# Kernel optimization log

Hardware: AMD Instinct MI355X
Metric: run time of the kernel (lower is better)

## Reference

```python
"""Hybrid decoder trunk: DEPTH layers of [adaLN-modulated RMSNorm -> parallel (dilated sliding-window attention | Mamba-2 SSD) branches merged by per-channel sigmoid gates -> output projection] and [adaLN-modulated RMSNorm -> SwiGLU FFN], then a final RMSNorm.

Inputs:  x (BATCH, SEQ, D_MODEL) float32, c (BATCH, D_MODEL) float32 conditioning vector, plus parameters.
Output:  (BATCH, SEQ, D_MODEL).
All token mixing is causal.
"""
import math
import jax, jax.numpy as jnp
from jax import lax
import numpy as np

D_MODEL = 2048
BATCH = 4
SEQ = 4096
DEPTH = 2

DILATED_GROUPS = ((128, 1), (512, 4), (2048, 16))
N_ATTN_GROUPS = len(DILATED_GROUPS)
HEADS_PER_GROUP = 4
HEAD_DIM = 128
N_ATTN_HEADS = N_ATTN_GROUPS * HEADS_PER_GROUP
QKV_W = N_ATTN_HEADS * HEAD_DIM
ATTN_OUT = HEADS_PER_GROUP * HEAD_DIM
REL_BUCKETS = 32
REL_MAX_DIST = 2048
D_INNER = 2 * D_MODEL
SSM_HEAD_DIM = 64
SSM_HEADS = D_INNER // SSM_HEAD_DIM
SSM_GROUPS = 8
D_STATE = 128
CONV_K = 4
CHUNK = 128
CONV_DIM = D_INNER + 2 * SSM_GROUPS * D_STATE
D_FF = ((8 * D_MODEL // 3 + 255) // 256) * 256
SPLITS = (QKV_W, QKV_W, QKV_W, D_INNER, CONV_DIM, SSM_HEADS, D_MODEL, D_MODEL)
N_IN = sum(SPLITS)
EPS = 1e-6


def rmsnorm(x, w):
    x32 = x.astype(jnp.float32)
    y = x32 * lax.rsqrt(jnp.mean(x32 * x32, axis=-1, keepdims=True) + EPS)
    return (y * w.astype(jnp.float32)).astype(x.dtype)


def t5_bucket(dist):
    """Unidirectional T5 bucket of a non-negative token distance."""
    exact = REL_BUCKETS // 2
    n = jnp.maximum(dist, 1).astype(jnp.float32)
    large = exact + (jnp.log(n / exact) / math.log(REL_MAX_DIST / exact)
                     * (REL_BUCKETS - exact)).astype(jnp.int32)
    large = jnp.minimum(large, REL_BUCKETS - 1)
    return jnp.where(dist < exact, dist, large)


def dilated_window_attention(q, k, v, bias_table, window, dilation):
    """Causal dilated sliding window: query t attends keys t - j*dilation, j = 0..window/dilation.
    Keys are gathered by stride (positions grouped by residue mod dilation), then a banded
    block pattern is swept over each residue subsequence.
    q, k, v: (B, S, Hg, Dh); bias_table: (REL_BUCKETS, Hg).
    Returns normalised output (B, S, Hg, Dh) and log softmax denominator (B, S, Hg)."""
    B, S, Hg, Dh = q.shape
    blk = window // dilation
    unit = blk * dilation
    Sp = -(-S // unit) * unit
    L = Sp // dilation
    nb = L // blk

    def to_blocks(t):
        t = jnp.pad(t, ((0, 0), (0, Sp - S), (0, 0), (0, 0)))
        t = t.reshape(B, L, dilation, Hg, Dh).transpose(0, 2, 1, 3, 4)
        return t.reshape(B, dilation, nb, blk, Hg, Dh)

    qb, kb, vb = to_blocks(q), to_blocks(k), to_blocks(v)

    def with_prev(t):
        prev = jnp.pad(t[:, :, :-1], ((0, 0), (0, 0), (1, 0), (0, 0), (0, 0), (0, 0)))
        return jnp.concatenate([prev, t], axis=3)

    kk, vv = with_prev(kb), with_prev(vb)
    logits = jnp.einsum('brnqhd,brnkhd->brnhqk', qb, kk).astype(jnp.float32) / math.sqrt(Dh)

    qi = jnp.arange(blk)[:, None]
    kj = jnp.arange(2 * blk)[None, :]
    steps = blk + qi - kj
    band = (steps >= 0) & (steps <= blk)
    first = (jnp.arange(nb) == 0)[:, None, None]
    valid = band[None] & ~(first & (kj < blk)[None])
    bucket = t5_bucket(jnp.clip(steps, 0, blk) * dilation)
    bias = bias_table[bucket].astype(jnp.float32).transpose(2, 0, 1)

    logits = jnp.where(valid[None, None, :, None], logits + bias[None, None, None], -jnp.inf)
    m = jnp.max(logits, axis=-1, keepdims=True)
    p = jnp.exp(logits - m)
    s = jnp.sum(p, axis=-1, keepdims=True)
    o = jnp.einsum('brnhqk,brnkhd->brnqhd', (p / s).astype(v.dtype), vv)
    lse = (m + jnp.log(s))[..., 0]

    o = o.reshape(B, dilation, L, Hg, Dh).transpose(0, 2, 1, 3, 4).reshape(B, Sp, Hg, Dh)[:, :S]
    lse = lse.transpose(0, 1, 2, 4, 3).reshape(B, dilation, L, Hg)
    lse = lse.transpose(0, 2, 1, 3).reshape(B, Sp, Hg)[:, :S]
    return o, lse


def ssd_chunked(xs, dt, A, Bm, Cm):
    """Mamba-2 SSD: h_t = exp(dt_t A) h_{t-1} + dt_t B_t x_t^T, y_t = C_t h_t, chunked form.
    xs: (B, S, H, P), dt: (B, S, H), A: (H,), Bm, Cm: (B, S, G, N). Returns (B, S, H, P) float32."""
    Bsz, S, H, P = xs.shape
    G, N = Bm.shape[2], Bm.shape[3]
    R = H // G
    nc = S // CHUNK
    f32 = jnp.float32
    x = xs.astype(f32).reshape(Bsz, nc, CHUNK, G, R, P)
    dtc = dt.astype(f32).reshape(Bsz, nc, CHUNK, G, R)
    Bc = Bm.astype(f32).reshape(Bsz, nc, CHUNK, G, N)
    Cc = Cm.astype(f32).reshape(Bsz, nc, CHUNK, G, N)
    acum = jnp.cumsum(dtc * A.astype(f32).reshape(G, R), axis=2)
    xdt = x * dtc[..., None]

    at = jnp.moveaxis(acum, 2, -1)
    seg = at[..., :, None] - at[..., None, :]
    tril = jnp.tril(jnp.ones((CHUNK, CHUNK), dtype=bool))
    Ldec = jnp.exp(jnp.where(tril, seg, -jnp.inf))
    cb = jnp.einsum('bclgn,bcsgn->bcgls', Cc, Bc)
    y_diag = jnp.einsum('bcgrls,bcsgrp->bclgrp', cb[:, :, :, None] * Ldec, xdt)

    decay_states = jnp.exp(acum[:, :, -1:] - acum)
    states = jnp.einsum('bclgn,bclgrp->bcgrpn', Bc, xdt * decay_states[..., None])
    chunk_decay = jnp.exp(acum[:, :, -1])

    def step(h, inp):
        st, dec = inp
        return h * dec[..., None, None] + st, h

    h0 = jnp.zeros_like(states[:, 0])
    _, prev = lax.scan(step, h0, (jnp.moveaxis(states, 1, 0), jnp.moveaxis(chunk_decay, 1, 0)))
    prev = jnp.moveaxis(prev, 0, 1)

    y_off = jnp.einsum('bclgn,bcgrpn,bclgr->bclgrp', Cc, prev, jnp.exp(acum))
    return (y_diag + y_off).reshape(Bsz, S, H, P)


def causal_depthwise_conv(u, w, b):
    S = u.shape[1]
    up = jnp.pad(u, ((0, 0), (CONV_K - 1, 0), (0, 0)))
    out = b
    for j in range(CONV_K):
        out = out + up[:, j:j + S] * w[j]
    return out


def mixer(h, rel_bias, w_in, conv_w, conv_b, dt_bias, a_log, d_skip, ssm_norm_w,
          w_attn_proj, w_ssm_proj, w_out):
    B, S, _ = h.shape
    proj = h @ w_in
    q, k, v, z, xbc, dt_raw, g_attn, g_ssm = jnp.split(
        proj, np.cumsum(SPLITS)[:-1].tolist(), axis=-1)

    q = q.reshape(B, S, N_ATTN_GROUPS, HEADS_PER_GROUP, HEAD_DIM)
    k = k.reshape(B, S, N_ATTN_GROUPS, HEADS_PER_GROUP, HEAD_DIM)
    v = v.reshape(B, S, N_ATTN_GROUPS, HEADS_PER_GROUP, HEAD_DIM)
    outs, lses = [], []
    for g, (window, dilation) in enumerate(DILATED_GROUPS):
        o, lse = dilated_window_attention(
            q[:, :, g], k[:, :, g], v[:, :, g],
            rel_bias[:, g * HEADS_PER_GROUP:(g + 1) * HEADS_PER_GROUP], window, dilation)
        outs.append(o)
        lses.append(lse)
    wts = jax.nn.softmax(jnp.stack(lses, axis=0), axis=0)
    attn = jnp.sum(wts[..., None] * jnp.stack(outs, axis=0).astype(jnp.float32), axis=0)
    attn = attn.astype(h.dtype).reshape(B, S, ATTN_OUT)

    xbc = jax.nn.silu(causal_depthwise_conv(xbc, conv_w, conv_b))
    xs, Bm, Cm = jnp.split(xbc, [D_INNER, D_INNER + SSM_GROUPS * D_STATE], axis=-1)
    xs = xs.reshape(B, S, SSM_HEADS, SSM_HEAD_DIM)
    dt = jax.nn.softplus(dt_raw.astype(jnp.float32) + dt_bias.astype(jnp.float32))
    A = -jnp.exp(a_log.astype(jnp.float32))
    y = ssd_chunked(xs, dt, A, Bm.reshape(B, S, SSM_GROUPS, D_STATE),
                    Cm.reshape(B, S, SSM_GROUPS, D_STATE))
    y = y + d_skip.astype(jnp.float32)[:, None] * xs.astype(jnp.float32)
    y = y.reshape(B, S, D_INNER) * jax.nn.silu(z.astype(jnp.float32))
    y = y.reshape(B, S, SSM_GROUPS, D_INNER // SSM_GROUPS)
    y = y * lax.rsqrt(jnp.mean(y * y, axis=-1, keepdims=True) + EPS)
    y = (y.reshape(B, S, D_INNER) * ssm_norm_w.astype(jnp.float32)).astype(h.dtype)

    merged = jax.nn.sigmoid(g_attn) * (attn @ w_attn_proj) + jax.nn.sigmoid(g_ssm) * (y @ w_ssm_proj)
    return merged @ w_out


def swiglu(h, w_ffn_in, w_ffn_out):
    hg, hu = jnp.split(h @ w_ffn_in, 2, axis=-1)
    return (jax.nn.silu(hg) * hu) @ w_ffn_out


def setup_inputs(seed: int = 0) -> dict:
    key = jax.random.key(seed)
    ks = jax.random.split(key, 24)
    f32 = jnp.float32

    def nrm(k, shape, s):
        return jax.random.normal(k, shape, f32) * s

    dt0 = jnp.exp(jax.random.uniform(ks[10], (DEPTH, SSM_HEADS), f32)
                  * (math.log(0.1) - math.log(0.001)) + math.log(0.001))
    return {
        "x": nrm(ks[0], (BATCH, SEQ, D_MODEL), 1.0),
        "c": nrm(ks[1], (BATCH, D_MODEL), 1.0),
        "rel_bias": nrm(ks[2], (REL_BUCKETS, N_ATTN_HEADS), 0.5),
        "norm1_w": 1.0 + nrm(ks[3], (DEPTH, D_MODEL), 0.05),
        "norm2_w": 1.0 + nrm(ks[4], (DEPTH, D_MODEL), 0.05),
        "w_mod": nrm(ks[5], (DEPTH, D_MODEL, 6 * D_MODEL), D_MODEL ** -0.5),
        "b_mod": nrm(ks[6], (DEPTH, 6 * D_MODEL), 0.01),
        "w_in": nrm(ks[7], (DEPTH, D_MODEL, N_IN), D_MODEL ** -0.5),
        "conv_w": nrm(ks[8], (DEPTH, CONV_K, CONV_DIM), CONV_K ** -0.5),
        "conv_b": nrm(ks[9], (DEPTH, CONV_DIM), 0.01),
        "dt_bias": dt0 + jnp.log(-jnp.expm1(-dt0)),
        "a_log": jnp.log(jax.random.uniform(ks[11], (DEPTH, SSM_HEADS), f32, 1.0, 16.0)),
        "d_skip": 1.0 + nrm(ks[12], (DEPTH, SSM_HEADS), 0.1),
        "ssm_norm_w": 1.0 + nrm(ks[13], (DEPTH, D_INNER), 0.05),
        "w_attn_proj": nrm(ks[14], (DEPTH, ATTN_OUT, D_MODEL), ATTN_OUT ** -0.5),
        "w_ssm_proj": nrm(ks[15], (DEPTH, D_INNER, D_MODEL), D_INNER ** -0.5),
        "w_out": nrm(ks[16], (DEPTH, D_MODEL, D_MODEL), D_MODEL ** -0.5),
        "w_ffn_in": nrm(ks[17], (DEPTH, D_MODEL, 2 * D_FF), D_MODEL ** -0.5),
        "w_ffn_out": nrm(ks[18], (DEPTH, D_FF, D_MODEL), D_FF ** -0.5),
        "final_norm_w": 1.0 + nrm(ks[19], (D_MODEL,), 0.05),
    }


def reference(x, c, rel_bias, norm1_w, norm2_w, w_mod, b_mod, w_in, conv_w, conv_b,
              dt_bias, a_log, d_skip, ssm_norm_w, w_attn_proj, w_ssm_proj, w_out,
              w_ffn_in, w_ffn_out, final_norm_w):
    c_act = jax.nn.silu(c)
    for l in range(DEPTH):
        mod = (c_act @ w_mod[l] + b_mod[l])[:, None, :]
        sh1, sc1, g1, sh2, sc2, g2 = jnp.split(mod, 6, axis=-1)
        h = rmsnorm(x, norm1_w[l]) * (1.0 + sc1) + sh1
        x = x + g1 * mixer(h, rel_bias, w_in[l], conv_w[l], conv_b[l], dt_bias[l], a_log[l],
                           d_skip[l], ssm_norm_w[l], w_attn_proj[l], w_ssm_proj[l], w_out[l])
        h = rmsnorm(x, norm2_w[l]) * (1.0 + sc2) + sh2
        x = x + g2 * swiglu(h, w_ffn_in[l], w_ffn_out[l])
    return rmsnorm(x, final_norm_w)
```

## Files before the change

kernel.hip:

```cpp
#include <hip/hip_runtime.h>
#include <hip/hip_cooperative_groups.h>
#include <cstdio>
#include <cstdint>
#include <cmath>
namespace cg = cooperative_groups;
namespace pg8 {
#define PG8_LAS __attribute__((address_space(3)))
typedef unsigned short bf16_t;
typedef short bf16x8 __attribute__((ext_vector_type(8)));
typedef float f32x4 __attribute__((ext_vector_type(4)));
typedef unsigned u32x4 __attribute__((ext_vector_type(4)));
__device__ __forceinline__ int lane_id_mbcnt() { int l; asm volatile("v_mbcnt_lo_u32_b32 %0, -1, 0\n\tv_mbcnt_hi_u32_b32 %0, -1, %0" : "=v"(l)); return l; }
constexpr int BM = 256, BK = 64, HALF = 128, HTB = HALF * BK * 2  , STAGE_BYTES = 8 * HTB, NXCD = 8, WGM = 8;

__host__ __device__ __forceinline__ int lds_byte(int r, int c) { const int st = (r >> 4) * 2 + (c >> 5), rr = r & 15, cc = c & 31, ob = rr * 64 + cc * 2; return st * 1024 + (ob ^ (((ob >> 9) & 1) << 5)); }
__host__ __device__ __forceinline__ void stage_rc(int b, int& R, int& C) { const int st = b / 1024, sb = b % 1024, swz = sb ^ (((sb >> 9) & 1) << 5); R = (st >> 1) * 16 + swz / 64; C = (st & 1) * 32 + (swz % 64) / 2; }
__host__ __device__ __forceinline__ int perm32(int rho) { const int n = rho >> 4, i = rho & 15; return 8 * (i >> 2) + 4 * n + (i & 3); }

struct Unit { int pm, pn; };
struct Gemm { const bf16_t* A; const bf16_t* Bt; int M, N, K, lda; };

struct StaticOrder {
    int nM, nN, nwg, G, c;
    __host__ __device__ void init(int M, int N, int G_, int c_) { nM = M / BM; nN = N / BM; nwg = nM * nN; G = G_; c = c_; }
// ... 40 lines not shown
                    if (sg || zs) { f32x4 t0, t1;
#pragma unroll
                        for (int j = 0; j < 4; ++j) { t0[j] = __expf(-v0[j]); t1[j] = __expf(-v1[j]); }
#pragma unroll
                        for (int j = 0; j < 4; ++j) { t0[j] = __builtin_amdgcn_rcpf(1.f + t0[j]); t1[j] = __builtin_amdgcn_rcpf(1.f + t1[j]); }
                        if (sg) { v0 = t0; v1 = t1; } else { v0 = v0 * t0; v1 = v1 * t1; } }
                    u32x4 w; w.x = cvt_pk_bf16(v0[0], v0[1]); w.y = cvt_pk_bf16(v0[2], v0[3]); w.z = cvt_pk_bf16(v1[0], v1[1]); w.w = cvt_pk_bf16(v1[2], v1[3]);
                    *(u32x4*)(rowp + bj * HALF) = w; } }
    }
};
template <int MODE> struct EpiGate {
    static constexpr bool PERM = true, AFTER_DRAIN = false;
    bf16_t* O; int ldc; const bf16_t* G; int ldg;
    __device__ __forceinline__ void operator()(const f32x4 (&acc)[2][2][4][2], const Unit& u, int wr, int wc, int fr, int fq) const {
        const int row0 = u.pm * BM + wr * 64 + fr; const int col0 = u.pn * BM + wc * 32 + 8 * fq;
#pragma unroll
        for (int ai = 0; ai < 2; ++ai)
#pragma unroll
            for (int m = 0; m < 4; ++m) { const size_t row = (size_t)(row0 + ai * HALF + m * 16);
#pragma unroll
                for (int bj = 0; bj < 2; ++bj) { const int col = col0 + bj * HALF;
                    const u32x4 gv = *(const u32x4*)(G + row * ldg + col);
                    f32x4 v0 = acc[ai][bj][m][0], v1 = acc[ai][bj][m][1];
                    v0[0] *= bflo(gv.x); v0[1] *= bfhi(gv.x); v0[2] *= bflo(gv.y); v0[3] *= bfhi(gv.y);
                    v1[0] *= bflo(gv.z); v1[1] *= bfhi(gv.z); v1[2] *= bflo(gv.w); v1[3] *= bfhi(gv.w);
                    bf16_t* op = O + row * ldc + col;
                    if (MODE == 1) { const u32x4 ov = *(const u32x4*)op;
                        v0[0] += bflo(ov.x); v0[1] += bfhi(ov.x); v0[2] += bflo(ov.y); v0[3] += bfhi(ov.y);
                        v1[0] += bflo(ov.z); v1[1] += bfhi(ov.z); v1[2] += bflo(ov.w); v1[3] += bfhi(ov.w); }
                    u32x4 w; w.x = cvt_pk_bf16(v0[0], v0[1]); w.y = cvt_pk_bf16(v0[2], v0[3]); w.z = cvt_pk_bf16(v1[0], v1[1]); w.w = cvt_pk_bf16(v1[2], v1[3]);
                    *(u32x4*)op = w; } }
    }
};
struct EpiRes {
    static constexpr bool PERM = false, AFTER_DRAIN = false;
    const float* xin; float* out; const float* gate; int gstride;
    __device__ __forceinline__ void operator()(const f32x4 (&acc)[2][2][4][2], const Unit& u, int wr, int wc, int fr, int fq) const {
        const int row0 = u.pm * BM + wr * 64 + fr; const int col0 = u.pn * BM + wc * 32 + 4 * fq;
        const float* gp = gate + (size_t)(u.pm >> 4) * gstride + col0;
        f32x4 gv[2][2];
#pragma unroll
        for (int bj = 0; bj < 2; ++bj)
#pragma unroll
            for (int n = 0; n < 2; ++n) gv[bj][n] = *(const f32x4*)(gp + bj * HALF + n * 16);
#pragma unroll
        for (int ai = 0; ai < 2; ++ai)
#pragma unroll
            for (int m = 0; m < 4; ++m) { const size_t off = (size_t)(row0 + ai * HALF + m * 16) * 2048 + col0;
#pragma unroll
                for (int bj = 0; bj < 2; ++bj)
#pragma unroll
                    for (int n = 0; n < 2; ++n) { const f32x4 xv = *(const f32x4*)(xin + off + bj * HALF + n * 16);
                        *(f32x4*)(out + off + bj * HALF + n * 16) = xv + gv[bj][n] * acc[ai][bj][m][n]; } }
    }
};
struct EpiSwiglu {
    static constexpr bool PERM = true, AFTER_DRAIN = false;
    bf16_t* O; int ldc;
    __device__ __forceinline__ void operator()(const f32x4 (&acc)[2][2][4][2], const Unit& u, int wr, int wc, int fr, int fq) const {
        const int row0 = u.pm * BM + wr * 64 + fr; const int col0 = u.pn * HALF + wc * 32 + 8 * fq;
#pragma unroll
        for (int ai = 0; ai < 2; ++ai)
#pragma unroll
            for (int m = 0; m < 4; ++m) { bf16_t* op = O + (size_t)(row0 + ai * HALF + m * 16) * ldc + col0;
                f32x4 v0, v1;
#pragma unroll
                for (int j = 0; j < 4; ++j) { v0[j] = siluf_(acc[ai][0][m][0][j]) * acc[ai][1][m][0][j]; v1[j] = siluf_(acc[ai][0][m][1][j]) * acc[ai][1][m][1][j]; }
                u32x4 w; w.x = cvt_pk_bf16(v0[0], v0[1]); w.y = cvt_pk_bf16(v0[2], v0[3]); w.z = cvt_pk_bf16(v1[0], v1[1]); w.w = cvt_pk_bf16(v1[2], v1[3]);
                *(u32x4*)op = w; }
    }
};

template <class Epi, class Sched, bool ALIGN_EPI = false, bool SP2 = false>
__device__ __forceinline__ void gemm_phase(PG8_LAS unsigned char* lds, const Gemm g, const Sched& S, const Epi& E, int wave_s) {
    int tid = wave_s * 64 + lane_id_mbcnt(); asm volatile("" : "+v"(tid));        const int wid = __builtin_amdgcn_readfirstlane(tid >> 6), lane = tid & 63, wr = wid >> 2, wc = wid & 3, fr = lane & 15, fq = lane >> 4;
    const int K = g.K, nt = K / BK;
    unsigned voffA[2], voffB[2];
#pragma unroll
    for (int i = 0; i < 2; ++i) { int R, C; stage_rc(tid * 16 + i * 8192, R, C); const int Rb = Epi::PERM ? ((R & ~31) + perm32(R & 31)) : R;
        voffA[i] = (unsigned)(R * g.lda + C) * 2u; voffB[i] = (unsigned)(Rb * K + C) * 2u; }
    const size_t kstep = (size_t)(BK * 2);
    const size_t hstepA = (size_t)HALF * g.lda * 2, hstepB = (size_t)HALF * K * 2;
    const size_t tstepA = 2 * hstepA, tstepB = 2 * hstepB;
    const unsigned ldsw = (unsigned)wid * 1024u;
    const int aoff = lds_byte(wr * 64 + fr, fq * 8), boff = lds_byte(wc * 32 + fr, fq * 8);
#define PG8_SA(b, h) (((b) * 2 + (h)) * HTB)
#define PG8_SB(b, h) ((4 + (b) * 2 + (h)) * HTB)
#define PG8_STAGE(bufoff, gbase, voff) do { _Pragma("unroll") for (int _i = 0; _i < 2; ++_i) \
        __builtin_amdgcn_global_load_lds((const unsigned*)((const char*)(gbase) + (voff)[_i]), (PG8_LAS unsigned*)(lds + (bufoff) + ldsw + _i * 8192), 16, 0, 0); } while (0)
#define PG8_LDA(dst, b, h) do { _Pragma("unroll") for (int m = 0; m < 4; ++m) _Pragma("unroll") for (int k = 0; k < 2; ++k) dst[m][k] = *(const PG8_LAS bf16x8*)(lds + PG8_SA(b, h) + aoff + m * 2048 + k * 1024); } while (0)
#define PG8_LDB(dst, b, h) do { _Pragma("unroll") for (int n = 0; n < 2; ++n) _Pragma("unroll") for (int k = 0; k < 2; ++k) dst[n][k] = *(const PG8_LAS bf16x8*)(lds + PG8_SB(b, h) + boff + n * 2048 + k * 1024); } while (0)
#define PG8_MMA(ai, bj, At, Bt) do { __builtin_amdgcn_s_setprio(1); _Pragma("unroll") for (int m = 0; m < 4; ++m) _Pragma("unroll") for (int n = 0; n < 2; ++n) _Pragma("unroll") for (int k = 0; k < 2; ++k) \
        acc[ai][bj][m][n] = __builtin_amdgcn_mfma_f32_16x16x32_bf16(Bt[n][k], At[m][k], acc[ai][bj][m][n], 0, 0, 0); __builtin_amdgcn_s_setprio(0); } while (0)
#define PG8_WAIT_V(n) asm volatile("s_waitcnt vmcnt(" #n ")" ::: "memory")
#define PG8_WAIT_L(n) asm volatile("s_waitcnt lgkmcnt(" #n ")" ::: "memory")
#define PG8_BAR __builtin_amdgcn_s_barrier()
#define PG8_SCHED __builtin_amdgcn_sched_barrier(0)
    Unit cur, nxt; int ui = 0;
    if (!S.next(0, cur)) return;
    f32x4 acc[2][2][4][2];
#pragma unroll
    for (int a = 0; a < 2; ++a)
#pragma unroll
        for (int b = 0; b < 2; ++b)
#pragma unroll
            for (int m = 0; m < 4; ++m)
// ... 56 lines not shown
        if constexpr (!Epi::AFTER_DRAIN) { E(acc, cur, wr, wc, fr, fq); S.done(cur); }
        if (!has_next) break;
#pragma unroll
        for (int a = 0; a < 2; ++a)
#pragma unroll
            for (int b = 0; b < 2; ++b)
#pragma unroll
                for (int m = 0; m < 4; ++m)
#pragma unroll
                    for (int n = 0; n < 2; ++n) acc[a][b][m][n] = (f32x4){0.f, 0.f, 0.f, 0.f};
        cur = nxt; cA = nA; cB = nB; ++ui;
        if constexpr (ALIGN_EPI) { if (wr == 1) PG8_BAR; }
    }
    PG8_WAIT_V(0);
    if constexpr (!ALIGN_EPI) { if (wr == 0) PG8_BAR; }
    PG8_BAR;
    if constexpr (Epi::AFTER_DRAIN) { E.fused(acc, cur, wr, wc, fr, fq, lds, wid, lane); S.done(cur); }
#undef PG8_SA
#undef PG8_SB
#undef PG8_STAGE
#undef PG8_LDA
#undef PG8_LDB
#undef PG8_MMA
#undef PG8_WAIT_V
#undef PG8_WAIT_L
#undef PG8_BAR
#undef PG8_SCHED
}
}
#define LAS __attribute__((address_space(3)))
typedef unsigned short bf16_t;
typedef short bf16x8 __attribute__((ext_vector_type(8)));
typedef short s16x4 __attribute__((ext_vector_type(4)));
typedef float f32x4 __attribute__((ext_vector_type(4)));
typedef unsigned u32x4 __attribute__((ext_vector_type(4)));
typedef unsigned u32x2 __attribute__((ext_vector_type(2)));
using pg8::cvt_pk_bf16; using pg8::bflo; using pg8::bfhi; using pg8::siluf_;

constexpr int D_MODEL = 2048, SEQ = 4096, M_TOK = 16384;
constexpr int NPROJ = pg8::NPROJ;
constexpr int N_IN = 19008, D_FF = 5632;
constexpr int COL_Q = 0, COL_K = 1536, COL_V = 3072, COL_Z = 4608, COL_XBC = 8704, COL_GA = 14848, COL_GS = 16896;
constexpr int NPHASE = 22;

constexpr size_t MiB = 1u << 20;
constexpr size_t WS_CTL = 0, CTL_ZERO_BYTES = 1 * MiB;
constexpr size_t WS_MOD = 65536;
constexpr size_t WS_LSE = 1 * MiB;
constexpr size_t WS_DT = 2 * MiB;
constexpr size_t WS_W = 8 * MiB;
constexpr size_t WO_IN = 0, WO_A = 78643200, WO_S = 80740352, WO_O = 97517568, WO_FI = 105906176, WO_FO = 152043520, WL_BYTES = 175112192;
constexpr size_t WS_H = WS_W + 2 * WL_BYTES;
constexpr size_t WS_PROJ = WS_H + (size_t)M_TOK * 2048 * 2;
constexpr size_t WS_END = WS_PROJ + (size_t)M_TOK * NPROJ * 2;
constexpr int LDS_BYTES = 147456;

struct Args { const float* in[20]; float* out; unsigned char* ws; int ph_lo, ph_hi; };

template <int CTRL> __device__ __forceinline__ float dpp_f(float v) { return __int_as_float(__builtin_amdgcn_update_dpp(0, __float_as_int(v), CTRL, 0xf, 0xf, false)); }
__device__ __forceinline__ float xor16_sum(float v) { const auto r = __builtin_amdgcn_permlane16_swap(__float_as_uint(v), __float_as_uint(v), false, false); return __uint_as_float(r[0]) + __uint_as_float(r[1]); }
__device__ __forceinline__ float xor32_sum(float v) { const auto r = __builtin_amdgcn_permlane32_swap(__float_as_uint(v), __float_as_uint(v), false, false); return __uint_as_float(r[0]) + __uint_as_float(r[1]); }
__device__ __forceinline__ float xor16_max(float v) { const auto r = __builtin_amdgcn_permlane16_swap(__float_as_uint(v), __float_as_uint(v), false, false); return fmaxf(__uint_as_float(r[0]), __uint_as_float(r[1])); }
__device__ __forceinline__ float xor32_max(float v) { const auto r = __builtin_amdgcn_permlane32_swap(__float_as_uint(v), __float_as_uint(v), false, false); return fmaxf(__uint_as_float(r[0]), __uint_as_float(r[1])); }
__device__ __forceinline__ float wave_sum(float v) {
    v += dpp_f<0x128>(v); v += dpp_f<0x124>(v); v += dpp_f<0x122>(v); v += dpp_f<0x121>(v);
    v = xor16_sum(v); v = xor32_sum(v);
    return v;
}
__device__ __forceinline__ float wave_incl_scan(float v, int lane) {
#pragma unroll
    for (int o = 1; o < 64; o <<= 1) { const float t = __int_as_float(__builtin_amdgcn_ds_bpermute(((lane - o) & 63) << 2, __float_as_int(v))); if (lane >= o) v += t; }
    return v;
}
__device__ __forceinline__ float lane63(float v) { return __int_as_float(__builtin_amdgcn_readlane(__float_as_int(v), 63)); }
typedef short v4i16_t __attribute__((ext_vector_type(4)));
__device__ __forceinline__ s16x4 ldtr(LAS unsigned char* p) { return __builtin_bit_cast(s16x4, __builtin_amdgcn_ds_read_tr16_b64_v4i16((LAS v4i16_t*)p)); }
__device__ __forceinline__ bf16x8 cat8(s16x4 lo, s16x4 hi) { return (bf16x8){lo[0], lo[1], lo[2], lo[3], hi[0], hi[1], hi[2], hi[3]}; }
__device__ __forceinline__ f32x4 mfma16(bf16x8 a, bf16x8 b, f32x4 c) { return __builtin_amdgcn_mfma_f32_16x16x32_bf16(a, b, c, 0, 0, 0); }
#define LDS_WAIT() asm volatile("s_waitcnt lgkmcnt(0)" ::: "memory")

__device__ __forceinline__ void tr_item(const float* W, int Nsrc, bf16_t* WT, int K, int k0, int s0, int n0, LAS float* scr, int lane) {
    const int c = lane & 7;
    if (s0 < 0) {
#pragma unroll
        for (int j = 0; j < 4; ++j) { const int n = (lane >> 3) + 8 * j; *(u32x4*)(WT + (size_t)(n0 + n) * K + k0 + 8 * c) = (u32x4){0u, 0u, 0u, 0u}; }
        return;
    }
    { const float* wp = W + (size_t)(k0 + (lane >> 5)) * Nsrc + s0 + (lane & 31); float v[32];
#pragma unroll
        for (int i = 0; i < 32; ++i) v[i] = wp[(size_t)(2 * i) * Nsrc];
#pragma unroll
        for (int i = 0; i < 32; ++i) scr[(2 * i + (lane >> 5)) * 33 + (lane & 31)] = v[i]; }
    LDS_WAIT();
#pragma unroll
    for (int j = 0; j < 4; ++j) { const int n = (lane >> 3) + 8 * j; const LAS float* s = scr + (8 * c) * 33 + n;
        u32x4 o; o.x = cvt_pk_bf16(s[0 * 33], s[1 * 33]); o.y = cvt_pk_bf16(s[2 * 33], s[3 * 33]); o.z = cvt_pk_bf16(s[4 * 33], s[5 * 33]); o.w = cvt_pk_bf16(s[6 * 33], s[7 * 33]);
        *(u32x4*)(WT + (size_t)(n0 + n) * K + k0 + 8 * c) = o; }
    LDS_WAIT();
}

struct SideItem { const float* src; bf16_t* dst; int nsrc; int mode; };
constexpr int IPL32 = 38400 + 1024 + 8192 + 4096 + 22528 + 11264;
__device__ __forceinline__ SideItem side_decode(const Args& a, int l, int it, int lane);
__device__ __forceinline__ void side_issue(const SideItem& s, float (&v)[16]);
__device__ __forceinline__ void side_drain(const SideItem& s, const float (&v)[16]);
__device__ __forceinline__ void phase_prep(const Args& a, LAS unsigned char* lds, int tid, int lane, int wave, int bx, int G, int nlayers) {
    float* MOD = (float*)(a.ws + WS_MOD);
// ... 23 lines not shown
        const int l = it / IPL; int r = it % IPL;
        unsigned char* wb = a.ws + WS_W + (size_t)l * WL_BYTES;
        if (r < 19200) { const int kb = r / 600, nb = r % 600, n0 = nb * 32;
            const int s0 = n0 < 14848 ? n0 : (n0 < 18944 ? n0 + 64 : (n0 < 19008 ? 14848 + (n0 - 18944) : -1));
            tr_item(a.in[7] + (size_t)l * 2048 * N_IN, N_IN, (bf16_t*)(wb + WO_IN), 2048, kb * 64, s0, n0, scr, lane); continue; }
        r -= 19200;
        if (r < 512) { const int kb = r >> 6, nb = r & 63; tr_item(a.in[14] + (size_t)l * 512 * 2048, 2048, (bf16_t*)(wb + WO_A), 512, kb * 64, nb * 32, nb * 32, scr, lane); continue; }
        r -= 512;
        if (r < 4096) { const int kb = r >> 6, nb = r & 63; tr_item(a.in[15] + (size_t)l * 4096 * 2048, 2048, (bf16_t*)(wb + WO_S), 4096, kb * 64, nb * 32, nb * 32, scr, lane); continue; }
        r -= 4096;
        if (r < 2048) { const int kb = r >> 6, nb = r & 63; tr_item(a.in[16] + (size_t)l * 2048 * 2048, 2048, (bf16_t*)(wb + WO_O), 2048, kb * 64, nb * 32, nb * 32, scr, lane); continue; }
        r -= 2048;
        if (r < 11264) { const int kb = r / 352, nb = r % 352, n0 = nb * 32, t = n0 >> 8, j = n0 & 255;
            const int s0 = j < 128 ? 128 * t + j : D_FF + 128 * t + (j - 128);
            tr_item(a.in[17] + (size_t)l * 2048 * 2 * D_FF, 2 * D_FF, (bf16_t*)(wb + WO_FI), 2048, kb * 64, s0, n0, scr, lane); continue; }
        r -= 11264;
        { const int kb = r >> 6, nb = r & 63; tr_item(a.in[18] + (size_t)l * D_FF * 2048, 2048, (bf16_t*)(wb + WO_FO), D_FF, kb * 64, nb * 32, nb * 32, scr, lane); }
    }
    if (nlayers == 1) {
        for (int it = 32 * NGW + gw; it < IPL32; it += NGW) { float v[16]; const SideItem sd = side_decode(a, 1, it, lane); side_issue(sd, v); side_drain(sd, v); }
    }
}

template <bool FINAL>
__device__ __forceinline__ void phase_norm(const float* x, const float* w, const float* sc, const float* sh, bf16_t* H, float* outf, int lane, int gw, int NGW) {
    for (int blk = gw; blk < M_TOK / 8; blk += NGW) {
        const int m0 = blk * 8, b = m0 >> 12;
        f32x4 A[8], B[8];
#pragma unroll
        for (int j = 0; j < 8; ++j) { const int col = 4 * (lane + 64 * j); A[j] = *(const f32x4*)(w + col);
            if (!FINAL) { const f32x4 scv = *(const f32x4*)(sc + (size_t)b * 12288 + col); A[j] = A[j] * (1.0f + scv); B[j] = *(const f32x4*)(sh + (size_t)b * 12288 + col); } }
        f32x4 v[8], nx[8];
        { const f32x4* xr = (const f32x4*)(x + (size_t)m0 * 2048) + lane;
#pragma unroll
            for (int j = 0; j < 8; ++j) nx[j] = xr[64 * j]; }
#pragma unroll 1
        for (int r = 0; r < 8; ++r) { const int m = m0 + r;
#pragma unroll
            for (int j = 0; j < 8; ++j) v[j] = nx[j];
            if (r + 1 < 8) { const f32x4* xr = (const f32x4*)(x + (size_t)(m + 1) * 2048) + lane;
#pragma unroll
                for (int j = 0; j < 8; ++j) nx[j] = xr[64 * j]; }
            float ss = 0.f;
#pragma unroll
            for (int j = 0; j < 8; ++j) ss += (v[j].x * v[j].x + v[j].y * v[j].y) + (v[j].z * v[j].z + v[j].w * v[j].w);
            ss = wave_sum(ss);
            const float rstd = 1.0f / sqrtf(ss * (1.0f / 2048.0f) + 1e-6f);
#pragma unroll
            for (int j = 0; j < 8; ++j) { const int col = 4 * (lane + 64 * j);
                if (FINAL) { *(f32x4*)(outf + (size_t)m * 2048 + col) = v[j] * rstd * A[j]; }
                else { const f32x4 o = v[j] * rstd * A[j] + B[j];
                    u32x2 pk; pk.x = cvt_pk_bf16(o.x, o.y); pk.y = cvt_pk_bf16(o.z, o.w);
                    *(u32x2*)(H + (size_t)m * 2048 + col) = pk; } }
        }
    }
}

__device__ __forceinline__ void att_decode(int u, int& g, int& b, int& hh, int& d, int& r, int& n) {
    g = u >> 9; const int rem = u & 511; b = rem >> 7; hh = (rem >> 5) & 3; const int bi = rem & 31;
    d = g == 0 ? 1 : (g == 1 ? 4 : 16); const int nb = 32 / d; r = bi / nb; n = bi % nb;
}
__device__ __forceinline__ void phase_attn(bf16_t* P, float* LSE, const float* rel_bias, LAS unsigned char* lds, int bx, int G, int tid_) {
    int tid = tid_; asm volatile("" : "+v"(tid)); const int lane = tid & 63, wave = __builtin_amdgcn_readfirstlane(tid >> 6);
    constexpr int RS = 272;
    LAS unsigned char* Ks = lds; LAS unsigned char* Vs = lds + 256 * RS; LAS float* biasT = (LAS float*)(lds + 2 * 256 * RS);
    const int l15 = lane & 15, q4 = lane >> 4, qi = 16 * wave + l15;
    int u = bx; if (u >= 1536) return;
    u32x4 kr[8], vr[8]; bf16x8 Qn[4];
#define ATT_LOAD(uu) do { int g_, b_, hh_, d_, r_, n_; att_decode((uu), g_, b_, hh_, d_, r_, n_); const int colq_ = g_ * 512 + hh_ * 128; \
        _Pragma("unroll") for (int i = 0; i < 8; ++i) { const int idx = tid + 512 * i, key = idx >> 4, ch = idx & 15; const int si = (n_ - 1) * 128 + key; \
            kr[i] = (u32x4){0u, 0u, 0u, 0u}; vr[i] = (u32x4){0u, 0u, 0u, 0u}; \
            if (n_ > 0 || i >= 4) { const bf16_t* rp = P + (size_t)(b_ * SEQ + si * d_ + r_) * NPROJ + colq_ + ch * 8; kr[i] = *(const u32x4*)(rp + COL_K); vr[i] = *(const u32x4*)(rp + COL_V); } } \
        { const bf16_t* qp_ = P + (size_t)(b_ * SEQ + (n_ * 128 + qi) * d_ + r_) * NPROJ + colq_; \
          _Pragma("unroll") for (int ks = 0; ks < 4; ++ks) Qn[ks] = *(const bf16x8*)(qp_ + 32 * ks + 8 * q4); } } while (0)
    ATT_LOAD(u);
    for (;;) {
        int g, b, hh, d, r, n; att_decode(u, g, b, hh, d, r, n);
        const int colq = g * 512 + hh * 128;
#pragma unroll
        for (int i = 0; i < 8; ++i) { const int idx = tid + 512 * i, key = idx >> 4, ch = idx & 15;
            *(LAS u32x4*)(Ks + key * RS + ch * 16) = kr[i]; *(LAS u32x4*)(Vs + key * RS + ch * 16) = vr[i]; }
        if (tid < 160) { const int steps = tid - 15; float bv = -INFINITY;
            if (steps >= 0 && steps <= 128) { const int dist = steps * d; int bk;
                if (dist < 16) bk = dist; else { const int lg = 16 + (int)(logf((float)dist / 16.0f) / 4.852030263919617f * 16.0f); bk = lg < 31 ? lg : 31; }
                bv = rel_bias[bk * 12 + g * 4 + hh]; }
            biasT[tid] = bv; }
        bf16x8 Qf[4];
#pragma unroll
        for (int ks = 0; ks < 4; ++ks) Qf[ks] = Qn[ks];
        __syncthreads();
        const int un = u + G;
        if (un < 1536) ATT_LOAD(un);
        const size_t tq = (size_t)(b * SEQ + (n * 128 + qi) * d + r);
        bf16_t* qp = P + tq * NPROJ + colq;
        f32x4 S[9];
        LAS unsigned char* kbase = Ks + (16 * wave + l15) * RS + q4 * 16;
#pragma unroll
        for (int tt = 0; tt < 9; ++tt) { S[tt] = (f32x4){0.f, 0.f, 0.f, 0.f};
#pragma unroll
            for (int ks = 0; ks < 4; ++ks) { const bf16x8 Kf = *(const LAS bf16x8*)(kbase + tt * 16 * RS + ks * 64); S[tt] = mfma16(Kf, Qf[ks], S[tt]); } }
        __builtin_amdgcn_sched_barrier(0);
        const float scale = 0.08838834764831845f;
        float mx = -INFINITY;
        {
            const LAS float* bp = biasT + (143 + l15 - 4 * q4);
#pragma unroll
// ... 365 lines not shown
__device__ __forceinline__ void xcd_barrier(const XcdBarrier& b) {
    asm volatile("s_waitcnt vmcnt(0)" ::: "memory");
    __syncthreads();
    if (b.w0 == 0 && pg8::lane_id_mbcnt() == 0) {
        unsigned* bar = b.bar; asm volatile("" : "+s"(bar));
        __builtin_amdgcn_s_waitcnt(0);
        unsigned nloc = b.st[0], nx = b.st[1];
        if (nloc == 0u) { xcd_barrier_complete(bar, b.x, nloc, nx); b.st[0] = nloc; b.st[1] = nx; }
        const unsigned old = xb_add(&bar[XB_XSUB(b.x)], 1u);
        const unsigned gen = old / nloc;
        if (old + 1u == (gen + 1u) * nloc) {
            __builtin_amdgcn_fence(__ATOMIC_RELEASE, "agent");
            asm volatile("s_waitcnt vmcnt(0)" ::: "memory");
            const unsigned og = xb_add(&bar[XB_TOP], 1u);
            const unsigned tg = og / nx;
            if (og + 1u == (tg + 1u) * nx) xb_add(&bar[XB_TOPGEN], 1u);
            else XB_SPIN(xb_ld(&bar[XB_TOPGEN]) == tg, bar);
            __builtin_amdgcn_fence(__ATOMIC_ACQUIRE, "agent");
            xb_add(&bar[XB_XGEN(b.x)], 1u);
            asm volatile("s_waitcnt vmcnt(0)" ::: "memory");
        } else {
            XB_SPIN(xb_ld(&bar[XB_XGEN(b.x)]) == gen, bar);
            __builtin_amdgcn_fence(__ATOMIC_ACQUIRE, "agent");
            asm volatile("s_waitcnt vmcnt(0)" ::: "memory");
        }
    }
    __syncthreads();
}

#ifndef PROBE_MODE
#define PROBE_MODE 0
#endif
#ifndef PROBE_VAR
#define PROBE_VAR 0
#endif
#ifndef MK_SINGLE
#define MK_SINGLE 1
#endif
__global__ void __launch_bounds__(512, 2) fwd_kernel(Args a) {
    extern __shared__ __attribute__((aligned(16))) unsigned char lds_raw[];
    LAS unsigned char* lds = (LAS unsigned char*)lds_raw;
    cg::grid_group grid = cg::this_grid();
    const int bx = blockIdx.x, G = gridDim.x, NGW = G * 8;
    const int tid0 = threadIdx.x;
    const int wv_s = __builtin_amdgcn_readfirstlane(tid0 >> 6);
    const int lo = a.ph_lo, hi = a.ph_hi;
    volatile LAS unsigned* MISC = (volatile LAS unsigned*)(lds + LDS_BYTES - 64);
    if (tid0 < 16) MISC[tid0] = 0u;
    __syncthreads();
    const XcdBarrier xbar = xcd_barrier_post((unsigned*)(a.ws + WS_CTL), MISC, tid0, wv_s);
#define PH_IDS int tid = wv_s * 64 + pg8::lane_id_mbcnt(); asm volatile("" : "+v"(tid)); const int lane = tid & 63, wave = __builtin_amdgcn_readfirstlane(tid >> 6), gw = bx * 8 + wave; (void)lane; (void)gw
    float* out = a.out;
#define PH_PTRS unsigned char* ws = a.ws; asm volatile("" : "+s"(ws)); float* MOD = (float*)(ws + WS_MOD); float* LSE = (float*)(ws + WS_LSE); float* DT = (float*)(ws + WS_DT); \
    bf16_t* H = (bf16_t*)(ws + WS_H); bf16_t* P = (bf16_t*)(ws + WS_PROJ); const float* mod = MOD + (size_t)l * 4 * 12288; unsigned char* wb = ws + WS_W + (size_t)l * WL_BYTES; \
    (void)LSE; (void)DT; (void)H; (void)P; (void)mod; (void)wb
#define IN(k) (lo <= (k) && (k) < hi)
#define SEAM(k) do { if (IN(k) && IN((k) + 1)) xcd_barrier(xbar); } while (0)
    if (lo < -1000) grid.sync();
    const bool side = false;
    if (IN(0)) { PH_IDS; phase_prep(a, lds, tid, lane, wave, bx, G, side ? 1 : 2); }
    SEAM(0);
#if PROBE_MODE == 5
    if (IN(0) && IN(1)) { { PH_IDS; phase_prep(a, lds, tid, lane, wave, bx, G, 2); } xcd_barrier(xbar); }
#endif
#pragma unroll 1
    for (int l = 0; l < 2; ++l) {
        const int pb = 1 + 10 * l;
        const float* xin = (l == 0) ? a.in[0] : out;
        if (IN(pb + 0)) { PH_PTRS; PH_IDS; phase_norm<false>(xin, a.in[3] + l * 2048, mod + 2048, mod, H, nullptr, lane, gw, NGW); }
        SEAM(pb + 0);
#if PROBE_MODE == 6
        if (IN(pb + 0) && IN(pb + 1)) { { PH_IDS; phase_norm<false>(xin, a.in[3] + l * 2048, mod + 2048, mod, H, nullptr, lane, gw, NGW); } grid.sync(); }
#endif
        if (IN(pb + 1)) { PH_PTRS; pg8::Gemm g{H, (const bf16_t*)(wb + WO_IN), M_TOK, NPROJ, 2048, 2048}; pg8::StaticOrder S; S.init(M_TOK, NPROJ, G, bx);
            pg8::EpiProj E{P, DT}; pg8::gemm_phase<pg8::EpiProj, pg8::StaticOrder, true, true>(lds, g, S, E, wv_s); }
        SEAM(pb + 1);
        if (IN(pb + 2)) { PH_PTRS; PH_IDS;
            phase_attn(P, LSE, a.in[2], lds, bx, G, tid);
            phase_convbc(P, H, a.in[8] + (size_t)l * 4 * 6144, a.in[9] + (size_t)l * 6144, tid, bx, G);
        }
        SEAM(pb + 2);
        if (IN(pb + 3)) { PH_PTRS; PH_IDS;
            for (int u = bx; u < 256; u += G) {
                const int xcd = u & 7, slot = u >> 3, gb = xcd * 4 + (slot >> 3), b = gb >> 3, hd = (gb & 7) * 8 + (slot & 7);
                if (l == 0 && side) ssd_unit<0, true>(P, H, DT, a.in[8] + (size_t)l * 4 * 6144, a.in[9] + (size_t)l * 6144, a.in[10][l * 64 + hd], -expf(a.in[11][l * 64 + hd]), a.in[12][l * 64 + hd], lds, b, hd, tid, lane, wave, a, gw, NGW);
                else ssd_unit<0, false>(P, H, DT, a.in[8] + (size_t)l * 4 * 6144, a.in[9] + (size_t)l * 6144, a.in[10][l * 64 + hd], -expf(a.in[11][l * 64 + hd]), a.in[12][l * 64 + hd], lds, b, hd, tid, lane, wave, a, gw, NGW); }
            phase_attn_merge(P, LSE, lane, gw, NGW);
        }
        SEAM(pb + 3);
        if (IN(pb + 4)) { PH_PTRS; PH_IDS; phase_merge(P, LSE, a.in[13] + (size_t)l * 4096, lane, gw, NGW); }
        SEAM(pb + 4);
        if (IN(pb + 5)) { PH_PTRS;
            { pg8::Gemm g{P + COL_Q, (const bf16_t*)(wb + WO_A), M_TOK, 2048, 512, NPROJ}; pg8::StaticOrder S; S.init(M_TOK, 2048, G, bx);
              pg8::EpiGate<0> E{H, 2048, P + COL_GA, NPROJ}; pg8::gemm_phase<pg8::EpiGate<0>, pg8::StaticOrder, true, true>(lds, g, S, E, wv_s); }
            { pg8::Gemm g{P + COL_Z, (const bf16_t*)(wb + WO_S), M_TOK, 2048, 4096, NPROJ}; pg8::StaticOrder S; S.init(M_TOK, 2048, G, bx);
              pg8::EpiGate<1> E{H, 2048, P + COL_GS, NPROJ}; pg8::gemm_phase<pg8::EpiGate<1>, pg8::StaticOrder, true, true>(lds, g, S, E, wv_s); }
        }
        SEAM(pb + 5);
#if PROBE_MODE > 0
        if (IN(pb + 5) && IN(pb + 6)) { PH_IDS;
#if PROBE_MODE == 1
            phase_attn(P, LSE, a.in[2], lds, bx, G, tid);
#elif PROBE_MODE == 2
            for (int u = bx; u < 256; u += G) {
                const int xcd = u & 7, slot = u >> 3, gb = xcd * 4 + (slot >> 3), b = gb >> 3, hd = (gb & 7) * 8 + (slot & 7);
                ssd_unit<PROBE_VAR, false>(P, H, DT, a.in[8] + (size_t)l * 4 * 6144, a.in[9] + (size_t)l * 6144, a.in[10][l * 64 + hd], -expf(a.in[11][l * 64 + hd]), a.in[12][l * 64 + hd], lds, b, hd, tid, lane, wave, a, gw, NGW); }
#elif PROBE_MODE == 3
            phase_merge(P, LSE, a.in[13] + (size_t)l * 4096, lane, gw, NGW);
#elif PROBE_MODE == 4
            phase_convbc(P, P + (size_t)200000000, a.in[8] + (size_t)l * 4 * 6144, a.in[9] + (size_t)l * 6144, tid, bx, G);
#endif
            grid.sync(); }
#endif
        if (IN(pb + 6)) { PH_PTRS; pg8::Gemm g{H, (const bf16_t*)(wb + WO_O), M_TOK, 2048, 2048, 2048}; pg8::StaticOrder S; S.init(M_TOK, 2048, G, bx);
            pg8::EpiRes E{xin, out, mod + 4096, 12288}; pg8::gemm_phase<pg8::EpiRes, pg8::StaticOrder, true, true>(lds, g, S, E, wv_s); }
        SEAM(pb + 6);
        if (IN(pb + 7)) { PH_PTRS; PH_IDS; phase_norm<false>(out, a.in[4] + l * 2048, mod + 8192, mod + 6144, H, nullptr, lane, gw, NGW); }
        SEAM(pb + 7);
        if (IN(pb + 8)) { PH_PTRS; pg8::Gemm g{H, (const bf16_t*)(wb + WO_FI), M_TOK, 2 * D_FF, 2048, 2048}; pg8::StaticOrder S; S.init(M_TOK, 2 * D_FF, G, bx);
            pg8::EpiSwiglu E{P, D_FF}; pg8::gemm_phase<pg8::EpiSwiglu, pg8::StaticOrder, true, true>(lds, g, S, E, wv_s); }
        SEAM(pb + 8);
        if (IN(pb + 9)) { PH_PTRS; pg8::Gemm g{P, (const bf16_t*)(wb + WO_FO), M_TOK, 2048, D_FF, D_FF}; pg8::StaticOrder S; S.init(M_TOK, 2048, G, bx);
            pg8::EpiRes E{out, out, mod + 10240, 12288}; pg8::gemm_phase<pg8::EpiRes, pg8::StaticOrder, true, true>(lds, g, S, E, wv_s); }
        SEAM(pb + 9);
    }
#if PROBE_MODE == 7
    if (IN(20) && IN(21)) { for (int i = 0; i < 20; ++i) grid.sync(); }
#endif
    if (IN(21)) { PH_IDS; phase_norm<true>(out, a.in[19], nullptr, nullptr, nullptr, out, lane, gw, NGW); }
#undef IN
#undef SEAM
}

extern "C" void kernel_launch(void* const* d_in, const int* in_sizes, int n_in, void* d_out, int out_size, void* d_ws, size_t ws_size, hipStream_t stream) {
    static int grid = 0;
    if (grid == 0) {
        if (n_in != 20 || out_size != M_TOK * D_MODEL || ws_size < WS_END + MiB) { fprintf(stderr, "kernel_launch: unexpected shapes (n_in %d out %d ws %zu need %zu)\n", n_in, out_size, ws_size, (size_t)WS_END); grid = -1; return; }
        int dev = 0, cus = 0, per_cu = 0;
        (void)hipGetDevice(&dev); (void)hipDeviceGetAttribute(&cus, hipDeviceAttributeMultiprocessorCount, dev);
        if (hipFuncSetAttribute((const void*)fwd_kernel, hipFuncAttributeMaxDynamicSharedMemorySize, LDS_BYTES) != hipSuccess) { fprintf(stderr, "kernel_launch: hipFuncSetAttribute failed\n"); grid = -1; return; }
        if (hipOccupancyMaxActiveBlocksPerMultiprocessor(&per_cu, (const void*)fwd_kernel, 512, LDS_BYTES) != hipSuccess || per_cu < 1) { fprintf(stderr, "kernel_launch: occupancy query gave %d\n", per_cu); per_cu = 1; }
        (void)hipGetLastError();
        grid = cus * 1;
        if (grid <= 0) grid = 256;
    }
    if (grid < 0) return;
    (void)hipMemsetAsync((char*)d_ws + WS_CTL, 0, 16384, stream);
    Args a{};
    for (int i = 0; i < 20; ++i) a.in[i] = (const float*)d_in[i];
    a.out = (float*)d_out; a.ws = (unsigned char*)d_ws;
    void* args[] = {&a};
#if MK_SINGLE
    a.ph_lo = 0; a.ph_hi = NPHASE;
    hipError_t e = hipLaunchCooperativeKernel((const void*)fwd_kernel, dim3(grid), dim3(512), args, LDS_BYTES, stream);
    if (e != hipSuccess) fprintf(stderr, "cooperative launch failed: %s (grid %d)\n", hipGetErrorString(e), grid);
#else
    for (int ph = 0; ph < NPHASE; ++ph) { a.ph_lo = ph; a.ph_hi = ph + 1;
        hipError_t e = hipLaunchCooperativeKernel((const void*)fwd_kernel, dim3(grid), dim3(512), args, LDS_BYTES, stream);
        if (e != hipSuccess) { fprintf(stderr, "cooperative launch %d failed: %s (grid %d)\n", ph, hipGetErrorString(e), grid); break; } }
#endif
}
```

Before: 6.152 ms.

## Keep residual stream in bf16 workspace to halve residual traffic

The fp32 residual stream in `out` becomes a bf16 buffer in workspace. The residual GEMM epilogues write bf16 through EpiRes2, and the RMSNorm phases read bf16 through phase_norm_b, with only the final norm writing fp32 output. This roughly halves the memory traffic of reading and writing the residual across the output-projection, FFN and norm phases. In exchange, residual accumulation loses precision across layers. The EpiRes2 column mapping (8*fq with n indexing adjacent 4-wide groups) also has to match the accumulator layout.

Result: no change. 6.043 ms (-1.8%).

```diff
diff --git a/kernel.hip b/kernel.hip
--- a/kernel.hip
+++ b/kernel.hip
@@ -116,6 +116,29 @@
 #pragma unroll
                     for (int n = 0; n < 2; ++n) { const f32x4 xv = *(const f32x4*)(xin + off + bj * HALF + n * 16);
                         *(f32x4*)(out + off + bj * HALF + n * 16) = xv + gv[bj][n] * acc[ai][bj][m][n]; } }
+    }
+};
+struct EpiRes2 {
+    static constexpr bool PERM = true, AFTER_DRAIN = false;
+    const float* xin_f; const bf16_t* xin_b; bf16_t* out; const float* gate; int gstride;
+    __device__ __forceinline__ void operator()(const f32x4 (&acc)[2][2][4][2], const Unit& u, int wr, int wc, int fr, int fq) const {
+        const int row0 = u.pm * BM + wr * 64 + fr; const int col0 = u.pn * BM + wc * 32 + 8 * fq;
+        const float* gp = gate + (size_t)(u.pm >> 4) * gstride + col0;
+        f32x4 g0[2], g1[2];
+#pragma unroll
+        for (int bj = 0; bj < 2; ++bj) { g0[bj] = *(const f32x4*)(gp + bj * HALF); g1[bj] = *(const f32x4*)(gp + bj * HALF + 4); }
+#pragma unroll
+        for (int ai = 0; ai < 2; ++ai)
+#pragma unroll
+            for (int m = 0; m < 4; ++m) { const size_t off = (size_t)(row0 + ai * HALF + m * 16) * 2048 + col0;
+#pragma unroll
+                for (int bj = 0; bj < 2; ++bj) { f32x4 x0, x1;
+                    if (xin_f) { x0 = *(const f32x4*)(xin_f + off + bj * HALF); x1 = *(const f32x4*)(xin_f + off + bj * HALF + 4); }
+                    else { const u32x4 xv = *(const u32x4*)(xin_b + off + bj * HALF);
+                        x0 = (f32x4){bflo(xv.x), bfhi(xv.x), bflo(xv.y), bfhi(xv.y)}; x1 = (f32x4){bflo(xv.z), bfhi(xv.z), bflo(xv.w), bfhi(xv.w)}; }
+                    const f32x4 v0 = x0 + g0[bj] * acc[ai][bj][m][0], v1 = x1 + g1[bj] * acc[ai][bj][m][1];
+                    u32x4 w; w.x = cvt_pk_bf16(v0[0], v0[1]); w.y = cvt_pk_bf16(v0[2], v0[3]); w.z = cvt_pk_bf16(v1[0], v1[1]); w.w = cvt_pk_bf16(v1[2], v1[3]);
+                    *(u32x4*)(out + off + bj * HALF) = w; } }
     }
 };
 struct EpiSwiglu {
@@ -278,7 +301,8 @@
 constexpr size_t WO_IN = 0, WO_A = 78643200, WO_S = 80740352, WO_O = 97517568, WO_FI = 105906176, WO_FO = 152043520, WL_BYTES = 175112192;
 constexpr size_t WS_H = WS_W + 2 * WL_BYTES;
 constexpr size_t WS_PROJ = WS_H + (size_t)M_TOK * 2048 * 2;
-constexpr size_t WS_END = WS_PROJ + (size_t)M_TOK * NPROJ * 2;
+constexpr size_t WS_XB = WS_PROJ + (size_t)M_TOK * NPROJ * 2;
+constexpr size_t WS_END = WS_XB + (size_t)M_TOK * 2048 * 2;
 constexpr int LDS_BYTES = 147456;
 
 struct Args { const float* in[20]; float* out; unsigned char* ws; int ph_lo, ph_hi; };
@@ -408,6 +432,42 @@
                 else { const f32x4 o = v[j] * rstd * A[j] + B[j];
                     u32x2 pk; pk.x = cvt_pk_bf16(o.x, o.y); pk.y = cvt_pk_bf16(o.z, o.w);
                     *(u32x2*)(H + (size_t)m * 2048 + col) = pk; } }
+        }
+    }
+}
+
+template <bool FINAL>
+__device__ __forceinline__ void phase_norm_b(const bf16_t* xb, const float* w, const float* sc, const float* sh, bf16_t* H, float* outf, int lane, int gw, int NGW) {
+    for (int blk = gw; blk < M_TOK / 8; blk += NGW) {
+        const int m0 = blk * 8, b = m0 >> 12;
+        f32x4 A0[4], A1[4], B0[4], B1[4];
+#pragma unroll
+        for (int j = 0; j < 4; ++j) { const int col = 8 * (lane + 64 * j); A0[j] = *(const f32x4*)(w + col); A1[j] = *(const f32x4*)(w + col + 4);
+            if (!FINAL) { const float* scp = sc + (size_t)b * 12288 + col; const float* shp = sh + (size_t)b * 12288 + col;
+                A0[j] = A0[j] * (1.0f + *(const f32x4*)scp); A1[j] = A1[j] * (1.0f + *(const f32x4*)(scp + 4)); B0[j] = *(const f32x4*)shp; B1[j] = *(const f32x4*)(shp + 4); } }
+        u32x4 nx[4];
+        { const u32x4* xr = (const u32x4*)(xb + (size_t)m0 * 2048) + lane;
+#pragma unroll
+            for (int j = 0; j < 4; ++j) nx[j] = xr[64 * j]; }
+#pragma unroll 1
+        for (int r = 0; r < 8; ++r) { const int m = m0 + r;
+            f32x4 v0[4], v1[4];
+#pragma unroll
+            for (int j = 0; j < 4; ++j) { const u32x4 q = nx[j]; v0[j] = (f32x4){bflo(q.x), bfhi(q.x), bflo(q.y), bfhi(q.y)}; v1[j] = (f32x4){bflo(q.z), bfhi(q.z), bflo(q.w), bfhi(q.w)}; }
+            if (r + 1 < 8) { const u32x4* xr = (const u32x4*)(xb + (size_t)(m + 1) * 2048) + lane;
+#pragma unroll
+                for (int j = 0; j < 4; ++j) nx[j] = xr[64 * j]; }
+            float ss = 0.f;
+#pragma unroll
+            for (int j = 0; j < 4; ++j) { const f32x4 q0 = v0[j] * v0[j], q1 = v1[j] * v1[j]; ss += ((q0.x + q0.y) + (q0.z + q0.w)) + ((q1.x + q1.y) + (q1.z + q1.w)); }
+            ss = wave_sum(ss);
+            const float rstd = 1.0f / sqrtf(ss * (1.0f / 2048.0f) + 1e-6f);
+#pragma unroll
+            for (int j = 0; j < 4; ++j) { const int col = 8 * (lane + 64 * j);
+                if (FINAL) { *(f32x4*)(outf + (size_t)m * 2048 + col) = v0[j] * rstd * A0[j]; *(f32x4*)(outf + (size_t)m * 2048 + col + 4) = v1[j] * rstd * A1[j]; }
+                else { const f32x4 o0 = v0[j] * rstd * A0[j] + B0[j], o1 = v1[j] * rstd * A1[j] + B1[j];
+                    u32x4 pk; pk.x = cvt_pk_bf16(o0.x, o0.y); pk.y = cvt_pk_bf16(o0.z, o0.w); pk.z = cvt_pk_bf16(o1.x, o1.y); pk.w = cvt_pk_bf16(o1.z, o1.w);
+                    *(u32x4*)(H + (size_t)m * 2048 + col) = pk; } }
         }
     }
 }
@@ -879,7 +939,7 @@
 #define PH_IDS int tid = wv_s * 64 + pg8::lane_id_mbcnt(); asm volatile("" : "+v"(tid)); const int lane = tid & 63, wave = __builtin_amdgcn_readfirstlane(tid >> 6), gw = bx * 8 + wave; (void)lane; (void)gw
     float* out = a.out;
 #define PH_PTRS unsigned char* ws = a.ws; asm volatile("" : "+s"(ws)); float* MOD = (float*)(ws + WS_MOD); float* LSE = (float*)(ws + WS_LSE); float* DT = (float*)(ws + WS_DT); \
-    bf16_t* H = (bf16_t*)(ws + WS_H); bf16_t* P = (bf16_t*)(ws + WS_PROJ); const float* mod = MOD + (size_t)l * 4 * 12288; unsigned char* wb = ws + WS_W + (size_t)l * WL_BYTES; \
+    bf16_t* H = (bf16_t*)(ws + WS_H); bf16_t* P = (bf16_t*)(ws + WS_PROJ); bf16_t* XB = (bf16_t*)(ws + WS_XB); (void)XB; const float* mod = MOD + (size_t)l * 4 * 12288; unsigned char* wb = ws + WS_W + (size_t)l * WL_BYTES; \
     (void)LSE; (void)DT; (void)H; (void)P; (void)mod; (void)wb
 #define IN(k) (lo <= (k) && (k) < hi)
 #define SEAM(k) do { if (IN(k) && IN((k) + 1)) xcd_barrier(xbar); } while (0)
@@ -893,12 +953,8 @@
 #pragma unroll 1
     for (int l = 0; l < 2; ++l) {
         const int pb = 1 + 10 * l;
-        const float* xin = (l == 0) ? a.in[0] : out;
-        if (IN(pb + 0)) { PH_PTRS; PH_IDS; phase_norm<false>(xin, a.in[3] + l * 2048, mod + 2048, mod, H, nullptr, lane, gw, NGW); }
+        if (IN(pb + 0)) { PH_PTRS; PH_IDS; if (l == 0) phase_norm<false>(a.in[0], a.in[3] + l * 2048, mod + 2048, mod, H, nullptr, lane, gw, NGW); else phase_norm_b<false>(XB, a.in[3] + l * 2048, mod + 2048, mod, H, nullptr, lane, gw, NGW); }
         SEAM(pb + 0);
-#if PROBE_MODE == 6
-        if (IN(pb + 0) && IN(pb + 1)) { { PH_IDS; phase_norm<false>(xin, a.in[3] + l * 2048, mod + 2048, mod, H, nullptr, lane, gw, NGW); } grid.sync(); }
-#endif
         if (IN(pb + 1)) { PH_PTRS; pg8::Gemm g{H, (const bf16_t*)(wb + WO_IN), M_TOK, NPROJ, 2048, 2048}; pg8::StaticOrder S; S.init(M_TOK, NPROJ, G, bx);
             pg8::EpiProj E{P, DT}; pg8::gemm_phase<pg8::EpiProj, pg8::StaticOrder, true, true>(lds, g, S, E, wv_s); }
         SEAM(pb + 1);
@@ -940,21 +996,21 @@
             grid.sync(); }
 #endif
         if (IN(pb + 6)) { PH_PTRS; pg8::Gemm g{H, (const bf16_t*)(wb + WO_O), M_TOK, 2048, 2048, 2048}; pg8::StaticOrder S; S.init(M_TOK, 2048, G, bx);
-            pg8::EpiRes E{xin, out, mod + 4096, 12288}; pg8::gemm_phase<pg8::EpiRes, pg8::StaticOrder, true, true>(lds, g, S, E, wv_s); }
+            pg8::EpiRes2 E{l == 0 ? a.in[0] : nullptr, XB, XB, mod + 4096, 12288}; pg8::gemm_phase<pg8::EpiRes2, pg8::StaticOrder, true, true>(lds, g, S, E, wv_s); }
         SEAM(pb + 6);
-        if (IN(pb + 7)) { PH_PTRS; PH_IDS; phase_norm<false>(out, a.in[4] + l * 2048, mod + 8192, mod + 6144, H, nullptr, lane, gw, NGW); }
+        if (IN(pb + 7)) { PH_PTRS; PH_IDS; phase_norm_b<false>(XB, a.in[4] + l * 2048, mod + 8192, mod + 6144, H, nullptr, lane, gw, NGW); }
         SEAM(pb + 7);
         if (IN(pb + 8)) { PH_PTRS; pg8::Gemm g{H, (const bf16_t*)(wb + WO_FI), M_TOK, 2 * D_FF, 2048, 2048}; pg8::StaticOrder S; S.init(M_TOK, 2 * D_FF, G, bx);
             pg8::EpiSwiglu E{P, D_FF}; pg8::gemm_phase<pg8::EpiSwiglu, pg8::StaticOrder, true, true>(lds, g, S, E, wv_s); }
         SEAM(pb + 8);
         if (IN(pb + 9)) { PH_PTRS; pg8::Gemm g{P, (const bf16_t*)(wb + WO_FO), M_TOK, 2048, D_FF, D_FF}; pg8::StaticOrder S; S.init(M_TOK, 2048, G, bx);
-            pg8::EpiRes E{out, out, mod + 10240, 12288}; pg8::gemm_phase<pg8::EpiRes, pg8::StaticOrder, true, true>(lds, g, S, E, wv_s); }
+            pg8::EpiRes2 E{nullptr, XB, XB, mod + 10240, 12288}; pg8::gemm_phase<pg8::EpiRes2, pg8::StaticOrder, true, true>(lds, g, S, E, wv_s); }
         SEAM(pb + 9);
     }
 #if PROBE_MODE == 7
     if (IN(20) && IN(21)) { for (int i = 0; i < 20; ++i) grid.sync(); }
 #endif
-    if (IN(21)) { PH_IDS; phase_norm<true>(out, a.in[19], nullptr, nullptr, nullptr, out, lane, gw, NGW); }
+    if (IN(21)) { PH_IDS; const bf16_t* XBf = (const bf16_t*)(a.ws + WS_XB); phase_norm_b<true>(XBf, a.in[19], nullptr, nullptr, nullptr, out, lane, gw, NGW); }
 #undef IN
 #undef SEAM
 }
```
